# Kernel optimization log

Measured on AMD Instinct MI355X. Metric: run time of the kernel, lower is better.

The kernel has to match this reference:

```python
import jax, jax.numpy as jnp
from jax import lax


D_MODEL = 2048
BATCH = 8
SEQ = 2048
DEPTH = 2

CHUNK = 64
N_MIXERS = 2
GLA_HEADS = 4
GLA_DK = D_MODEL // 2 // GLA_HEADS
GLA_DV = D_MODEL // GLA_HEADS
GLA_GATE_RANK = 16
GLA_TAU = 16.0
GLA_QK = GLA_HEADS * GLA_DK
GLA_IN_COLS = 2 * GLA_QK + 2 * D_MODEL + GLA_GATE_RANK
ATT_HEADS = 16
ATT_HD = D_MODEL // ATT_HEADS
LEFT_CHUNKS = 8
BAND_CHUNKS = LEFT_CHUNKS + 1
BAND = BAND_CHUNKS * CHUNK
REL_CLIP = 256
REL_SIZE = REL_CLIP + CHUNK
D_FF = 4 * D_MODEL
EPS = 1e-6
N_GLA = (DEPTH + 1) // 2
N_ATT = DEPTH // 2


def rmsnorm(x, g):
    xf = x.astype(jnp.float32)
    y = xf * lax.rsqrt(jnp.mean(xf * xf, axis=-1, keepdims=True) + EPS)
    return (y * g.astype(jnp.float32)).astype(x.dtype)


def gla_mixer(h, w_in, w_gate_up, b_gate, g_out, w_out):
    B, S, _ = h.shape
    N = S // CHUNK
    f32 = jnp.float32
    proj = h @ w_in
    q, k, v, r, z = jnp.split(proj, [GLA_QK, 2 * GLA_QK, 2 * GLA_QK + D_MODEL, 2 * GLA_QK + 2 * D_MODEL], axis=-1)
    logit = (z @ w_gate_up + b_gate).astype(f32)
    log_a = jax.nn.log_sigmoid(logit) / GLA_TAU

    def heads(t, d):
        return t.astype(f32).reshape(B, N, CHUNK, GLA_HEADS, d).transpose(0, 1, 3, 2, 4)

    qh = heads(q, GLA_DK) * (GLA_DK ** -0.5)
    kh = heads(k, GLA_DK)
    vh = heads(v, GLA_DV)
    b = jnp.cumsum(heads(log_a, GLA_DK), axis=3)
    b_last = b[:, :, :, -1:, :]
    q_dec = qh * jnp.exp(b)
    k_inv = kh * jnp.exp(-b)
    k_end = kh * jnp.exp(b_last - b)
    chunk_decay = jnp.exp(b_last[:, :, :, 0, :])

    causal = jnp.tril(jnp.ones((CHUNK, CHUNK), dtype=bool))
    A = jnp.where(causal, jnp.einsum('bnhcd,bnhsd->bnhcs', q_dec, k_inv), 0.0)
    o_intra = jnp.einsum('bnhcs,bnhsv->bnhcv', A, vh)

    def step(state, inp):
        q_n, k_n, v_n, dec_n = inp
        o_n = jnp.einsum('bhcd,bhdv->bhcv', q_n, state)
        state = dec_n[..., None] * state + jnp.einsum('bhcd,bhcv->bhdv', k_n, v_n)
        return state, o_n

    s0 = jnp.zeros((B, GLA_HEADS, GLA_DK, GLA_DV), f32)
    mv = lambda t: jnp.moveaxis(t, 1, 0)
    _, o_inter = lax.scan(step, s0, (mv(q_dec), mv(k_end), mv(vh), mv(chunk_decay)))
    o = o_intra + jnp.moveaxis(o_inter, 0, 1)
    o = o.transpose(0, 1, 3, 2, 4).reshape(B, S, GLA_HEADS, GLA_DV)
    o = o * lax.rsqrt(jnp.mean(o * o, axis=-1, keepdims=True) + EPS)
    o = o.reshape(B, S, D_MODEL) * g_out.astype(f32)
    o = o * jax.nn.silu(r.astype(f32))
    return (o.astype(h.dtype) @ w_out).astype(h.dtype)


def chunk_relattn_mixer(h, w_in, g_q, g_k, rel_bias, w_out):
    B, S, _ = h.shape
    N = S // CHUNK
    f32 = jnp.float32
    q, k, v = jnp.split(h @ w_in, 3, axis=-1)
    q = rmsnorm(q.reshape(B, S, ATT_HEADS, ATT_HD), g_q) * (ATT_HD ** -0.5)
    k = rmsnorm(k.reshape(B, S, ATT_HEADS, ATT_HD), g_k)
    v = v.reshape(B, S, ATT_HEADS, ATT_HD)
    pad = LEFT_CHUNKS * CHUNK
    kp = jnp.pad(k, ((0, 0), (pad, 0), (0, 0), (0, 0)))
    vp = jnp.pad(v, ((0, 0), (pad, 0), (0, 0), (0, 0)))
    c_idx = jnp.arange(CHUNK)[:, None]
    m_idx = jnp.arange(BAND)[None, :]
    dist = pad + c_idx - m_idx
    rel_idx = jnp.clip(dist, -(CHUNK - 1), REL_CLIP) + (CHUNK - 1)
    bias = rel_bias[:, rel_idx].astype(f32)
    key_pos = jnp.arange(BAND)
    qc = jnp.moveaxis(q.reshape(B, N, CHUNK, ATT_HEADS, ATT_HD), 1, 0)

    def one_chunk(args):
        q_n, n = args
        k_n = lax.dynamic_slice_in_dim(kp, n * CHUNK, BAND, axis=1)
        v_n = lax.dynamic_slice_in_dim(vp, n * CHUNK, BAND, axis=1)
        s = jnp.einsum('bchd,bmhd->bhcm', q_n, k_n).astype(f32) + bias
        valid = key_pos >= (LEFT_CHUNKS - n) * CHUNK
        s = jnp.where(valid, s, -jnp.inf)
        p = jax.nn.softmax(s, axis=-1)
        return jnp.einsum('bhcm,bmhd->bchd', p.astype(v_n.dtype), v_n)

    out = lax.map(one_chunk, (qc, jnp.arange(N)))
    out = jnp.moveaxis(out, 0, 1).reshape(B, S, D_MODEL)
    return (out @ w_out).astype(h.dtype)


def sqrelu_mlp(h, w_up, w_down):
    return jnp.square(jax.nn.relu(h @ w_up)) @ w_down


def setup_inputs(seed: int = 0) -> dict:
    key = jax.random.key(seed)
    ks = jax.random.split(key, 16)
    f32 = jnp.float32

    def nrm(k, shape, scale):
        return jax.random.normal(k, shape, f32) * scale

    return {
        'x': nrm(ks[0], (BATCH, SEQ, D_MODEL), 1.0),
        'norm_mix_g': 1.0 + nrm(ks[1], (DEPTH, D_MODEL), 0.02),
        'norm_mlp_g': 1.0 + nrm(ks[2], (DEPTH, D_MODEL), 0.02),
        'gla_w_in': nrm(ks[3], (N_GLA, D_MODEL, GLA_IN_COLS), D_MODEL ** -0.5),
        'gla_w_gate_up': nrm(ks[4], (N_GLA, GLA_GATE_RANK, GLA_QK), GLA_GATE_RANK ** -0.5),
        'gla_b_gate': nrm(ks[5], (N_GLA, GLA_QK), 0.1),
        'gla_g_out': 1.0 + nrm(ks[6], (N_GLA, D_MODEL), 0.02),
        'gla_w_out': nrm(ks[7], (N_GLA, D_MODEL, D_MODEL), D_MODEL ** -0.5),
        'att_w_in': nrm(ks[8], (N_ATT, D_MODEL, 3 * D_MODEL), D_MODEL ** -0.5),
        'att_g_q': 1.0 + nrm(ks[9], (N_ATT, ATT_HD), 0.02),
        'att_g_k': 1.0 + nrm(ks[10], (N_ATT, ATT_HD), 0.02),
        'att_rel_bias': nrm(ks[11], (N_ATT, ATT_HEADS, REL_SIZE), 0.2),
        'att_w_out': nrm(ks[12], (N_ATT, D_MODEL, D_MODEL), D_MODEL ** -0.5),
        'mlp_w_up': nrm(ks[13], (DEPTH, D_MODEL, D_FF), D_MODEL ** -0.5),
        'mlp_w_down': nrm(ks[14], (DEPTH, D_FF, D_MODEL), D_FF ** -0.5),
    }


def reference(x, norm_mix_g, norm_mlp_g, gla_w_in, gla_w_gate_up, gla_b_gate, gla_g_out, gla_w_out,
              att_w_in, att_g_q, att_g_k, att_rel_bias, att_w_out, mlp_w_up, mlp_w_down):
    for i in range(DEPTH):
        h = rmsnorm(x, norm_mix_g[i])
        j = i // N_MIXERS
        if i % N_MIXERS == 0:
            mix = gla_mixer(h, gla_w_in[j], gla_w_gate_up[j], gla_b_gate[j], gla_g_out[j], gla_w_out[j])
        else:
            mix = chunk_relattn_mixer(h, att_w_in[j], att_g_q[j], att_g_k[j], att_rel_bias[j], att_w_out[j])
        x = x + mix.astype(x.dtype)
        x = x + sqrelu_mlp(rmsnorm(x, norm_mlp_g[i]), mlp_w_up[i], mlp_w_down[i]).astype(x.dtype)
    return x
```

## Files before the change

### kernel.hip

```cpp
#include <hip/hip_runtime.h>
#include <hip/hip_cooperative_groups.h>
#include <cstdio>
#include <cstdint>
namespace cg = cooperative_groups;

namespace pg8 {
#define PG8_LAS __attribute__((address_space(3)))
typedef unsigned short bf16_t;
typedef short bf16x8 __attribute__((ext_vector_type(8)));
typedef float f32x4 __attribute__((ext_vector_type(4)));
typedef unsigned u32x4 __attribute__((ext_vector_type(4)));
constexpr int BM = 256, BK = 64, HALF = 128, HTB = HALF * BK * 2  , STAGE_BYTES = 8 * HTB, NXCD = 8, WGM = 8;

__host__ __device__ __forceinline__ int lds_byte(int r, int c) { const int st = (r >> 4) * 2 + (c >> 5), rr = r & 15, cc = c & 31, ob = rr * 64 + cc * 2; return st * 1024 + (ob ^ (((ob >> 9) & 1) << 5)); }
__host__ __device__ __forceinline__ void stage_rc(int b, int& R, int& C) { const int st = b / 1024, sb = b % 1024, swz = sb ^ (((sb >> 9) & 1) << 5); R = (st >> 1) * 16 + swz / 64; C = (st & 1) * 32 + (swz % 64) / 2; }
__host__ __device__ __forceinline__ int perm32(int rho) { const int n = rho >> 4, i = rho & 15; return 8 * (i >> 2) + 4 * n + (i & 3); }

struct Unit { int pm, pn; };
struct Gemm { const bf16_t* A; const bf16_t* Bt; int M, N, K; int krev; };

struct StaticOrder {
    int nM, nN, nwg, G, c, wgm;
    __host__ __device__ void init(int M, int N, int G_, int c_, int wgm_ = WGM) { nM = M / BM; nN = N / BM; nwg = nM * nN; G = G_; c = c_; wgm = wgm_; }
    __host__ __device__ bool next(int i, Unit& u) const {
        const long L = (long)i * G + c; if (L >= nwg) return false;
        int wgid = (int)L; { const int q = nwg / NXCD, r = nwg % NXCD, xcd = wgid % NXCD, off = wgid / NXCD; wgid = (xcd < r ? xcd * (q + 1) : r * (q + 1) + (xcd - r) * q) + off; }
        const int nig = wgm * nN, gid = wgid / nig, fm = gid * wgm, gsz = (nM - fm) < wgm ? (nM - fm) : wgm;
        u.pm = fm + ((wgid % nig) % gsz); u.pn = (wgid % nig) / gsz; return true;
    }
    __device__ __forceinline__ void a_ready(const Unit&) const {}
    __device__ __forceinline__ void done(const Unit&) const {}
};

__device__ __forceinline__ unsigned cvt_pk_bf16(float lo, float hi) { unsigned r; asm volatile("v_cvt_pk_bf16_f32 %0, %1, %2" : "=v"(r) : "v"(lo), "v"(hi)); return r; }
typedef float f32x2 __attribute__((ext_vector_type(2)));
typedef unsigned u32x2 __attribute__((ext_vector_type(2)));
template <int ACT> struct EpiBf16S {
    static constexpr bool PERM = true, AFTER_DRAIN = false;
    bf16_t* O; int ldc; const float* ssq;
    __device__ __forceinline__ void operator()(const f32x4 (&acc)[2][2][4][2], const Unit& u, int wr, int wc, int fr, int fq) const {
        const int row0 = u.pm * BM + wr * 64 + fr; const int col0 = u.pn * BM + wc * 32 + 8 * fq;
        float sv[2][4];
#pragma unroll
        for (int ai = 0; ai < 2; ++ai)
#pragma unroll
            for (int m = 0; m < 4; ++m) sv[ai][m] = ssq[row0 + ai * HALF + m * 16];
        asm volatile("" ::: "memory");
#pragma unroll
        for (int ai = 0; ai < 2; ++ai)
#pragma unroll
            for (int m = 0; m < 4; ++m) {
                const int row = row0 + ai * HALF + m * 16;
                const float rs = __builtin_amdgcn_rsqf(sv[ai][m] * (1.0f / 2048.0f) + 1e-6f);
                bf16_t* rowp = O + (size_t)row * ldc + col0;
#pragma unroll
                for (int bj = 0; bj < 2; ++bj) {
                    f32x4 v0 = acc[ai][bj][m][0] * rs, v1 = acc[ai][bj][m][1] * rs;
                    if (ACT == 1) {
#pragma unroll
                        for (int e = 0; e < 4; ++e) { float a = fmaxf(v0[e], 0.f); v0[e] = a * a; float b = fmaxf(v1[e], 0.f); v1[e] = b * b; }
                    }
                    u32x4 w; w.x = cvt_pk_bf16(v0[0], v0[1]); w.y = cvt_pk_bf16(v0[2], v0[3]); w.z = cvt_pk_bf16(v1[0], v1[1]); w.w = cvt_pk_bf16(v1[2], v1[3]);
                    *(u32x4*)(rowp + bj * HALF) = w;
                }
            }
    }
};
struct EpiRes {
    static constexpr bool PERM = false, AFTER_DRAIN = false;
    bf16_t* xb; float* outf; float* ssq; int ldc; int fin;
    __device__ __forceinline__ void operator()(const f32x4 (&acc)[2][2][4][2], const Unit& u, int wr, int wc, int fr, int fq) const {
        const int row0 = u.pm * BM + wr * 64 + fr; const int col0 = u.pn * BM + wc * 32 + 4 * fq;
#pragma unroll
        for (int ai = 0; ai < 2; ++ai) {
            u32x2 bv[4][2][2];
#pragma unroll
            for (int m = 0; m < 4; ++m) { const size_t off = (size_t)(row0 + ai * HALF + m * 16) * ldc + col0;
#pragma unroll
                for (int bj = 0; bj < 2; ++bj)
#pragma unroll
                    for (int n = 0; n < 2; ++n) bv[m][bj][n] = *(const u32x2*)(xb + off + bj * HALF + n * 16); }
            asm volatile("" ::: "memory");
#pragma unroll
            for (int m = 0; m < 4; ++m) {
                const int row = row0 + ai * HALF + m * 16;
                const size_t off = (size_t)row * ldc + col0;
                float s = 0.f;
#pragma unroll
                for (int bj = 0; bj < 2; ++bj)
#pragma unroll
                    for (int n = 0; n < 2; ++n) {
                        const size_t c = off + bj * HALF + n * 16;
                        const u32x2 w0 = bv[m][bj][n];
                        const f32x4 b = {__uint_as_float(w0.x << 16), __uint_as_float(w0.x & 0xffff0000u), __uint_as_float(w0.y << 16), __uint_as_float(w0.y & 0xffff0000u)};
                        const f32x4 o = b + acc[ai][bj][m][n];
                        if (fin) { *(f32x4*)(outf + c) = o; }
                        else { u32x2 w; w.x = cvt_pk_bf16(o[0], o[1]); w.y = cvt_pk_bf16(o[2], o[3]); *(u32x2*)(xb + c) = w;
                               s += (o[0] * o[0] + o[1] * o[1]) + (o[2] * o[2] + o[3] * o[3]); }
                    }
                if (!fin) { s += __shfl_xor(s, 16); s += __shfl_xor(s, 32); if (fq == 0) unsafeAtomicAdd(ssq + row, s); }
            }
            asm volatile("" ::: "memory");
        }
    }
};

template <class Epi, class Sched, bool ALIGN_EPI = false, bool SP2 = false>
__device__ __forceinline__ void gemm_phase(PG8_LAS unsigned char* lds, const Gemm g, const Sched& S, const Epi& E) {
    int tid_ = threadIdx.x; asm volatile("" : "+v"(tid_));
    const int tid = tid_, wid = __builtin_amdgcn_readfirstlane(tid >> 6), lane = tid & 63, wr = wid >> 2, wc = wid & 3, fr = lane & 15, fq = lane >> 4;
    const int K = g.K, nt = K / BK;
    unsigned voffA[2], voffB[2];
#pragma unroll
    for (int i = 0; i < 2; ++i) { int R, C; stage_rc(tid * 16 + i * 8192, R, C); const int Rb = Epi::PERM ? ((R & ~31) + perm32(R & 31)) : R;
        voffA[i] = (unsigned)(R * K + C) * 2u; voffB[i] = (unsigned)(Rb * K + C) * 2u; }
    const long kstep = g.krev ? -(long)(BK * 2) : (long)(BK * 2);
    const size_t kbase = g.krev ? (size_t)(nt - 1) * (size_t)(BK * 2) : (size_t)0;
    const size_t hstep = (size_t)HALF * K * 2;
    const size_t tstep = 2 * hstep;
    const unsigned ldsw = (unsigned)wid * 1024u;
    const int aoff = lds_byte(wr * 64 + fr, fq * 8), boff = lds_byte(wc * 32 + fr, fq * 8);
#define PG8_SA(b, h) (((b) * 2 + (h)) * HTB)
#define PG8_SB(b, h) ((4 + (b) * 2 + (h)) * HTB)
#define PG8_STAGE(bufoff, gbase, voff) do { _Pragma("unroll") for (int _i = 0; _i < 2; ++_i) \
        __builtin_amdgcn_global_load_lds((const unsigned*)((const char*)(gbase) + (voff)[_i]), (PG8_LAS unsigned*)(lds + (bufoff) + ldsw + _i * 8192), 16, 0, 0); } while (0)
#define PG8_LDA(dst, b, h) do { _Pragma("unroll") for (int m = 0; m < 4; ++m) _Pragma("unroll") for (int k = 0; k < 2; ++k) dst[m][k] = *(const PG8_LAS bf16x8*)(lds + PG8_SA(b, h) + aoff + m * 2048 + k * 1024); } while (0)
#define PG8_LDB(dst, b, h) do { _Pragma("unroll") for (int n = 0; n < 2; ++n) _Pragma("unroll") for (int k = 0; k < 2; ++k) dst[n][k] = *(const PG8_LAS bf16x8*)(lds + PG8_SB(b, h) + boff + n * 2048 + k * 1024); } while (0)
#define PG8_MMA(ai, bj, At, Bt) do { __builtin_amdgcn_s_setprio(1); _Pragma("unroll") for (int m = 0; m < 4; ++m) _Pragma("unroll") for (int n = 0; n < 2; ++n) _Pragma("unroll") for (int k = 0; k < 2; ++k) \
        acc[ai][bj][m][n] = __builtin_amdgcn_mfma_f32_16x16x32_bf16(Bt[n][k], At[m][k], acc[ai][bj][m][n], 0, 0, 0); __builtin_amdgcn_s_setprio(0); } while (0)
#define PG8_WAIT_V(n) asm volatile("s_waitcnt vmcnt(" #n ")" ::: "memory")
#define PG8_WAIT_L(n) asm volatile("s_waitcnt lgkmcnt(" #n ")" ::: "memory")
#define PG8_BAR __builtin_amdgcn_s_barrier()
#define PG8_SCHED __builtin_amdgcn_sched_barrier(0)
    Unit cur, nxt; int ui = 0;
    if (!S.next(0, cur)) return;
    f32x4 acc[2][2][4][2];
#pragma unroll
    for (int a = 0; a < 2; ++a)
#pragma unroll
        for (int b = 0; b < 2; ++b)
#pragma unroll
            for (int m = 0; m < 4; ++m)
#pragma unroll
                for (int n = 0; n < 2; ++n) acc[a][b][m][n] = (f32x4){0.f, 0.f, 0.f, 0.f};
    bf16x8 At[4][2], B0[2][2], B1[2][2];
    const char* cA = (const char*)g.A + (size_t)cur.pm * tstep + kbase; const char* cB = (const char*)g.Bt + (size_t)cur.pn * tstep + kbase;
    S.a_ready(cur);
    if constexpr (SP2) {
        PG8_STAGE(PG8_SB(0, 0), cB, voffB); PG8_STAGE(PG8_SB(0, 1), cB + hstep, voffB); PG8_STAGE(PG8_SA(0, 0), cA, voffA); PG8_STAGE(PG8_SA(0, 1), cA + hstep, voffA);
        if (wr == 1) PG8_BAR;
        PG8_WAIT_V(2); PG8_BAR;
        PG8_STAGE(PG8_SB(1, 0), cB + kstep, voffB); PG8_STAGE(PG8_SA(1, 0), cA + kstep, voffA); PG8_STAGE(PG8_SB(1, 1), cB + hstep + kstep, voffB);
        PG8_WAIT_V(6); PG8_BAR;
    } else {
        PG8_STAGE(PG8_SB(0, 0), cB, voffB); PG8_STAGE(PG8_SA(0, 0), cA, voffA); PG8_STAGE(PG8_SB(0, 1), cB + hstep, voffB); PG8_STAGE(PG8_SA(0, 1), cA + hstep, voffA);
        if (wr == 1) PG8_BAR;
        PG8_WAIT_V(4); PG8_BAR;
        PG8_STAGE(PG8_SB(1, 0), cB + kstep, voffB); PG8_STAGE(PG8_SA(1, 0), cA + kstep, voffA); PG8_STAGE(PG8_SB(1, 1), cB + hstep + kstep, voffB);
        PG8_WAIT_V(6); PG8_BAR;
    }
    for (;;) {
        const bool has_next = S.next(ui + 1, nxt);
        const char* nA = has_next ? (const char*)g.A + (size_t)nxt.pm * tstep + kbase : cA; const char* nB = has_next ? (const char*)g.Bt + (size_t)nxt.pn * tstep + kbase : cB;
        for (int t = 0; t < nt; t += 2) {
            const bool last = (t == nt - 2);
            const char* a1 = cA + (long)(t + 1) * kstep;
            const char* a2 = last ? nA : cA + (long)(t + 2) * kstep; const char* b2 = last ? nB : cB + (long)(t + 2) * kstep;
            const char* a3 = a2 + kstep; const char* b3 = b2 + kstep;
            if (last && has_next) S.a_ready(nxt);
            if constexpr (SP2) {
            PG8_LDB(B0, 0, 0); PG8_LDB(B1, 0, 1); PG8_SCHED; PG8_LDA(At, 0, 0); PG8_STAGE(PG8_SA(1, 1), a1 + hstep, voffA);
            PG8_WAIT_V(8); PG8_WAIT_L(0); PG8_BAR; PG8_MMA(0, 0, At, B0); PG8_MMA(0, 1, At, B1); PG8_BAR; PG8_SCHED;
            PG8_LDA(At, 0, 1); PG8_STAGE(PG8_SB(0, 0), b2, voffB); PG8_STAGE(PG8_SB(0, 1), b2 + hstep, voffB); PG8_STAGE(PG8_SA(0, 0), a2, voffA);
            PG8_WAIT_V(8); PG8_WAIT_L(0); PG8_BAR; PG8_MMA(1, 0, At, B0); PG8_MMA(1, 1, At, B1); PG8_BAR; PG8_SCHED;
            PG8_LDB(B0, 1, 0); PG8_LDB(B1, 1, 1); PG8_SCHED; PG8_LDA(At, 1, 0); PG8_STAGE(PG8_SA(0, 1), a2 + hstep, voffA);
            PG8_WAIT_V(8); PG8_WAIT_L(0); PG8_BAR; PG8_MMA(0, 0, At, B0); PG8_MMA(0, 1, At, B1); PG8_BAR; PG8_SCHED;
            PG8_LDA(At, 1, 1); PG8_STAGE(PG8_SB(1, 0), b3, voffB); PG8_STAGE(PG8_SB(1, 1), b3 + hstep, voffB); PG8_STAGE(PG8_SA(1, 0), a3, voffA);
            PG8_WAIT_V(8); PG8_WAIT_L(0); PG8_BAR; PG8_MMA(1, 0, At, B0); PG8_MMA(1, 1, At, B1); PG8_BAR; PG8_SCHED;
            } else {
            PG8_LDB(B0, 0, 0); PG8_SCHED; PG8_LDA(At, 0, 0); PG8_STAGE(PG8_SA(1, 1), a1 + hstep, voffA);
            PG8_WAIT_L(8); PG8_BAR; PG8_WAIT_L(0); PG8_MMA(0, 0, At, B0); PG8_BAR; PG8_SCHED;
            PG8_LDB(B1, 0, 1); PG8_STAGE(PG8_SB(0, 0), b2, voffB);
            PG8_BAR; PG8_WAIT_L(0); PG8_MMA(0, 1, At, B1); PG8_BAR;
            PG8_LDA(At, 0, 1); PG8_STAGE(PG8_SA(0, 0), a2, voffA);
            PG8_BAR; PG8_WAIT_L(0); PG8_MMA(1, 0, At, B0); PG8_BAR; PG8_SCHED;
            PG8_STAGE(PG8_SB(0, 1), b2 + hstep, voffB);
            PG8_WAIT_V(6); PG8_BAR; PG8_MMA(1, 1, At, B1); PG8_BAR;
            PG8_LDB(B0, 1, 0); PG8_SCHED; PG8_LDA(At, 1, 0); PG8_STAGE(PG8_SA(0, 1), a2 + hstep, voffA);
            PG8_WAIT_L(8); PG8_BAR; PG8_WAIT_L(0); PG8_MMA(0, 0, At, B0); PG8_BAR; PG8_SCHED;
            PG8_LDB(B1, 1, 1); PG8_STAGE(PG8_SB(1, 0), b3, voffB);
            PG8_BAR; PG8_WAIT_L(0); PG8_MMA(0, 1, At, B1); PG8_BAR;
            PG8_LDA(At, 1, 1); PG8_STAGE(PG8_SA(1, 0), a3, voffA);
            PG8_BAR; PG8_WAIT_L(0); PG8_MMA(1, 0, At, B0); PG8_BAR; PG8_SCHED;
            PG8_STAGE(PG8_SB(1, 1), b3 + hstep, voffB);
            PG8_WAIT_V(6); PG8_BAR; PG8_MMA(1, 1, At, B1); PG8_BAR;
            }
        }
        if constexpr (ALIGN_EPI) { if (wr == 0) PG8_BAR; }
        if constexpr (!Epi::AFTER_DRAIN) { E(acc, cur, wr, wc, fr, fq);
#ifdef REP_EPI
            if constexpr (Epi::PERM) { asm volatile("" ::: "memory"); E(acc, cur, wr, wc, fr, fq); }
#endif
            S.done(cur); }
        if (!has_next) break;
#pragma unroll
        for (int a = 0; a < 2; ++a)
#pragma unroll
            for (int b = 0; b < 2; ++b)
#pragma unroll
                for (int m = 0; m < 4; ++m)
#pragma unroll
                    for (int n = 0; n < 2; ++n) acc[a][b][m][n] = (f32x4){0.f, 0.f, 0.f, 0.f};
        cur = nxt; cA = nA; cB = nB; ++ui;
        if constexpr (ALIGN_EPI) { if (wr == 1) PG8_BAR; }
    }
    PG8_WAIT_V(0);
    if constexpr (!ALIGN_EPI) { if (wr == 0) PG8_BAR; }
    PG8_BAR;
    if constexpr (Epi::AFTER_DRAIN) { E.fused(acc, cur, wr, wc, fr, fq, lds, wid, lane); S.done(cur); }
#undef PG8_SA
#undef PG8_SB
#undef PG8_STAGE
#undef PG8_LDA
#undef PG8_LDB
#undef PG8_MMA
#undef PG8_WAIT_V
#undef PG8_WAIT_L
#undef PG8_BAR
#undef PG8_SCHED
}
}

#define LAS __attribute__((address_space(3)))
typedef unsigned short bf16;
typedef unsigned v4u __attribute__((ext_vector_type(4)));
typedef unsigned v2u __attribute__((ext_vector_type(2)));
typedef float f32x4 __attribute__((ext_vector_type(4)));
typedef float f32x2 __attribute__((ext_vector_type(2)));
typedef short bf16x8 __attribute__((ext_vector_type(8)));
typedef short s16x4 __attribute__((ext_vector_type(4)));
typedef short v4i16_t __attribute__((ext_vector_type(4)));
typedef __bf16 bf16x2_t __attribute__((ext_vector_type(2)));

constexpr int M_TOK = 16384, DM = 2048, FF = 8192, NPROJ = 6144, GLA_LD = 6160;
constexpr float EPS = 1e-6f, LOG2E = 1.4426950408889634f;
constexpr size_t MiB = 1u << 20;
constexpr size_t WS_SSQ = 0;
constexpr size_t WS_HSSQ = 256 * 1024;
constexpr size_t WS_WZT = 512 * 1024;
constexpr size_t WS_QK0 = 576 * 1024;
constexpr size_t WS_BAR = 704 * 1024;
constexpr size_t WS_DEC = 1 * MiB;
constexpr size_t WS_WIN = 4 * MiB, WS_WO = 28 * MiB, WS_WUP = 36 * MiB, WS_WDN = 68 * MiB;
constexpr size_t WS_XB = 100 * MiB;
constexpr size_t WS_U = 164 * MiB;
constexpr size_t WS_PROJ = 164 * MiB;
constexpr size_t WS_OG = 356 * MiB;
constexpr size_t WS_HPART = 420 * MiB;
constexpr size_t WS_END = 428 * MiB;
constexpr int LDS_BYTES = 147456;

#define LDS_WAIT() asm volatile("s_waitcnt lgkmcnt(0)" ::: "memory")
#define LBAR() do { asm volatile("s_waitcnt lgkmcnt(0)" ::: "memory"); __builtin_amdgcn_s_barrier(); asm volatile("" ::: "memory"); } while (0)

__device__ __forceinline__ unsigned pk2(float lo, float hi) { f32x2 v = {lo, hi}; bf16x2_t b = __builtin_convertvector(v, bf16x2_t); return __builtin_bit_cast(unsigned, b); }
__device__ __forceinline__ unsigned short f2bf(float f) { return (unsigned short)(pk2(f, 0.f) & 0xffffu); }
__device__ __forceinline__ float bflo(unsigned u) { return __uint_as_float(u << 16); }
__device__ __forceinline__ float bfhi(unsigned u) { return __uint_as_float(u & 0xffff0000u); }
__device__ __forceinline__ float wave_sum(float v) {
#pragma unroll
    for (int o = 1; o < 64; o <<= 1) v += __shfl_xor(v, o);
    return v;
}
__device__ __forceinline__ float dpp_sum16(float v) {
    v += __int_as_float(__builtin_amdgcn_update_dpp(0, __float_as_int(v), 0xB1, 0xF, 0xF, false));
    v += __int_as_float(__builtin_amdgcn_update_dpp(0, __float_as_int(v), 0x4E, 0xF, 0xF, false));
    v += __int_as_float(__builtin_amdgcn_update_dpp(0, __float_as_int(v), 0x141, 0xF, 0xF, false));
    v += __int_as_float(__builtin_amdgcn_update_dpp(0, __float_as_int(v), 0x140, 0xF, 0xF, false));
    return v;
}
__device__ __forceinline__ float xrow_sum(float v) {
    auto a = __builtin_amdgcn_permlane16_swap(__float_as_uint(v), __float_as_uint(v), false, false);
    v = __uint_as_float(a[0]) + __uint_as_float(a[1]);
    auto b = __builtin_amdgcn_permlane32_swap(__float_as_uint(v), __float_as_uint(v), false, false);
    return __uint_as_float(b[0]) + __uint_as_float(b[1]);
}
__device__ __forceinline__ float xrow_max(float v) {
    auto a = __builtin_amdgcn_permlane16_swap(__float_as_uint(v), __float_as_uint(v), false, false);
    v = fmaxf(__uint_as_float(a[0]), __uint_as_float(a[1]));
    auto b = __builtin_amdgcn_permlane32_swap(__float_as_uint(v), __float_as_uint(v), false, false);
    return fmaxf(__uint_as_float(b[0]), __uint_as_float(b[1]));
}
__device__ __forceinline__ s16x4 tr_read(const LAS unsigned char* p) { return __builtin_bit_cast(s16x4, __builtin_amdgcn_ds_read_tr16_b64_v4i16((LAS v4i16_t*)p)); }
__device__ __forceinline__ bf16x8 cat8(s16x4 a, s16x4 b) { return (bf16x8){a[0], a[1], a[2], a[3], b[0], b[1], b[2], b[3]}; }
__device__ __forceinline__ bf16x8 pack8(f32x4 a, f32x4 b) { v4u w; w.x = pk2(a[0], a[1]); w.y = pk2(a[2], a[3]); w.z = pk2(b[0], b[1]); w.w = pk2(b[2], b[3]); return __builtin_bit_cast(bf16x8, w); }
#define MFMA16(a, b, c) __builtin_amdgcn_mfma_f32_16x16x32_bf16((a), (b), (c), 0, 0, 0)

struct ConvTile { const float* src; const float* gk; bf16* dst; int ldw, K; };
__device__ __forceinline__ ConvTile conv_tile(int t, const float* Win, int ldwin, const float* gmix, const float* Wo, const float* Wup, const float* gmlp, const float* Wdn, unsigned char* ws) {
    constexpr int T_IN = 16 * 48, T_O = 16 * 16, T_UP = 16 * 64;
    ConvTile c;
    if (t < T_IN) { const int kb = t / 48, nb = t % 48; c.src = Win + (size_t)(128 * kb) * ldwin + 128 * nb; c.gk = gmix + 128 * kb; c.dst = (bf16*)(ws + WS_WIN) + (size_t)(128 * nb) * 2048 + 128 * kb; c.ldw = ldwin; c.K = 2048; return c; }
    t -= T_IN;
    if (t < T_O) { const int kb = t / 16, nb = t % 16; c.src = Wo + (size_t)(128 * kb) * 2048 + 128 * nb; c.gk = nullptr; c.dst = (bf16*)(ws + WS_WO) + (size_t)(128 * nb) * 2048 + 128 * kb; c.ldw = 2048; c.K = 2048; return c; }
    t -= T_O;
    if (t < T_UP) { const int kb = t / 64, nb = t % 64; c.src = Wup + (size_t)(128 * kb) * 8192 + 128 * nb; c.gk = gmlp + 128 * kb; c.dst = (bf16*)(ws + WS_WUP) + (size_t)(128 * nb) * 2048 + 128 * kb; c.ldw = 8192; c.K = 2048; return c; }
    t -= T_UP;
    { const int kb = t / 16, nb = t % 16; c.src = Wdn + (size_t)(128 * kb) * 2048 + 128 * nb; c.gk = nullptr; c.dst = (bf16*)(ws + WS_WDN) + (size_t)(128 * nb) * 8192 + 128 * kb; c.ldw = 2048; c.K = 8192; return c; }
}
__device__ __forceinline__ void convert_weights(const float* Win, int ldwin, const float* gmix, const float* Wo, const float* Wup, const float* gmlp, const float* Wdn,
                                                unsigned char* ws, LAS unsigned char* lds, int tid, int G) {
    asm volatile("" : "+v"(tid));
    constexpr int NT = 16 * 48 + 16 * 16 + 16 * 64 + 64 * 16;
    LAS float* scr = (LAS float*)lds;
    const int lr = tid >> 5, lc = (tid & 31) * 4;
    const int oc = tid & 15, on = tid >> 4;
    f32x4 r[8]; float gv[8];
    int t = blockIdx.x;
    if (t < NT) { const ConvTile c = conv_tile(t, Win, ldwin, gmix, Wo, Wup, gmlp, Wdn, ws);
#pragma unroll
        for (int i = 0; i < 8; ++i) { r[i] = __builtin_nontemporal_load((const f32x4*)(c.src + (size_t)(lr + 16 * i) * c.ldw + lc)); gv[i] = c.gk ? c.gk[lr + 16 * i] : 1.f; } }
    for (; t < NT; t += G) {
        const ConvTile c = conv_tile(t, Win, ldwin, gmix, Wo, Wup, gmlp, Wdn, ws);
        __syncthreads();
#pragma unroll
        for (int i = 0; i < 8; ++i) { LAS float* p = scr + (lr + 16 * i) * 129 + lc; p[0] = r[i][0] * gv[i]; p[1] = r[i][1] * gv[i]; p[2] = r[i][2] * gv[i]; p[3] = r[i][3] * gv[i]; }
        __syncthreads();
        if (t + G < NT) { const ConvTile cn = conv_tile(t + G, Win, ldwin, gmix, Wo, Wup, gmlp, Wdn, ws);
#pragma unroll
            for (int i = 0; i < 8; ++i) { r[i] = __builtin_nontemporal_load((const f32x4*)(cn.src + (size_t)(lr + 16 * i) * cn.ldw + lc)); gv[i] = cn.gk ? cn.gk[lr + 16 * i] : 1.f; } }
#pragma unroll
        for (int i = 0; i < 4; ++i) { const int n = on + 32 * i; const LAS float* sp = scr + (8 * oc) * 129 + n;
            v4u o; o.x = pk2(sp[0 * 129], sp[1 * 129]); o.y = pk2(sp[2 * 129], sp[3 * 129]); o.z = pk2(sp[4 * 129], sp[5 * 129]); o.w = pk2(sp[6 * 129], sp[7 * 129]);
            *(v4u*)(c.dst + (size_t)n * c.K + 8 * oc) = o; }
    }
    __syncthreads();
}

__device__ __forceinline__ float log_sigmoid(float x) { return fminf(x, 0.f) - __logf(1.f + __expf(-fabsf(x))); }
__device__ __forceinline__ void gla_prep(LAS unsigned char* lds, const bf16* xb, const bf16* WzT, const float* ssq0, const float* Wg, const float* bg, bf16* proj, float* dec,
                                         int tid, int lane, int w) {
    asm volatile("" : "+v"(tid), "+v"(lane)); asm volatile("" : "+s"(w));
    LAS float* zp = (LAS float*)lds;
    LAS float* zs = (LAS float*)(lds + 32768);
    const int g = lane >> 4, i16 = lane & 15;
    for (int unit = blockIdx.x; unit < 256; unit += gridDim.x) {
        const int tok0 = unit * 64;
        f32x4 za[4];
#pragma unroll
        for (int mt = 0; mt < 4; ++mt) za[mt] = (f32x4){0.f, 0.f, 0.f, 0.f};
#pragma unroll
        for (int ks = 0; ks < 8; ++ks) {
            const int k = w * 256 + ks * 32 + g * 8;
            const bf16x8 bf = *(const bf16x8*)(WzT + i16 * 2048 + k);
#pragma unroll
            for (int mt = 0; mt < 4; ++mt) { const bf16x8 af = *(const bf16x8*)(xb + (size_t)(tok0 + mt * 16 + i16) * 2048 + k); za[mt] = MFMA16(af, bf, za[mt]); }
        }
#pragma unroll
        for (int mt = 0; mt < 4; ++mt)
#pragma unroll
            for (int j = 0; j < 4; ++j) zp[(w * 64 + mt * 16 + 4 * g + j) * 16 + i16] = za[mt][j];
        __syncthreads();
#pragma unroll
        for (int e = 0; e < 2; ++e) { const int idx = tid + 512 * e, row = idx >> 4; float s = 0.f;
#pragma unroll
            for (int ww = 0; ww < 8; ++ww) s += zp[ww * 1024 + idx];
            zs[idx] = s * __builtin_amdgcn_rsqf(ssq0[tok0 + row] * (1.0f / 2048.0f) + EPS); }
        __syncthreads();
        const int c0 = 2 * tid;
        float wg0[16], wg1[16];
#pragma unroll
        for (int j = 0; j < 16; ++j) { const f32x2 t = *(const f32x2*)(Wg + j * 1024 + c0); wg0[j] = t.x; wg1[j] = t.y; }
        const f32x2 bgv = *(const f32x2*)(bg + c0);
        float b0 = 0.f, b1 = 0.f;
        unsigned* qp = (unsigned*)(proj + (size_t)tok0 * NPROJ + c0);
        unsigned q2[8], k2[8], q2n[8], k2n[8];
#pragma unroll
        for (int u = 0; u < 8; ++u) { const unsigned* p = qp + (size_t)u * (NPROJ / 2); q2[u] = p[0]; k2[u] = p[512]; }
        for (int t0 = 0; t0 < 64; t0 += 8) {
            if (t0 + 8 < 64) {
#pragma unroll
                for (int u = 0; u < 8; ++u) { const unsigned* p = qp + (size_t)(t0 + 8 + u) * (NPROJ / 2); q2n[u] = p[0]; k2n[u] = p[512]; }
            }
            asm volatile("" ::: "memory");
#pragma unroll
            for (int u = 0; u < 8; ++u) {
                const int t = t0 + u;
                float l0 = bgv.x, l1 = bgv.y;
#pragma unroll
                for (int j4 = 0; j4 < 4; ++j4) { const f32x4 z = *(const LAS f32x4*)(zs + t * 16 + j4 * 4);
#pragma unroll
                    for (int e = 0; e < 4; ++e) { l0 += z[e] * wg0[j4 * 4 + e]; l1 += z[e] * wg1[j4 * 4 + e]; } }
                b0 += log_sigmoid(l0) * (1.0f / 16.0f); b1 += log_sigmoid(l1) * (1.0f / 16.0f);
                unsigned* p = qp + (size_t)t * (NPROJ / 2);
                const float e0 = __expf(b0), e1 = __expf(b1), i0 = __expf(-b0), i1 = __expf(-b1);
                p[0] = pk2(bflo(q2[u]) * 0.0625f * e0, bfhi(q2[u]) * 0.0625f * e1);
                p[512] = pk2(bflo(k2[u]) * i0, bfhi(k2[u]) * i1);
            }
            asm volatile("" ::: "memory");
#pragma unroll
            for (int u = 0; u < 8; ++u) { q2[u] = q2n[u]; k2[u] = k2n[u]; }
        }
        *(f32x2*)(dec + (size_t)unit * 1024 + c0) = (f32x2){__expf(b0), __expf(b1)};
        __syncthreads();
    }
}

__device__ __forceinline__ void gla_scan(LAS unsigned char* lds, const bf16* proj, const float* dec, const float* qk0, bf16* og, float* hssq, int tid, int lane, int w) {
    asm volatile("" : "+v"(tid), "+v"(lane)); asm volatile("" : "+s"(w));
    constexpr int QS = 528, VS = 144, XS = 272;
    constexpr int QD = 0, KI = 33792, VV = 67584, AB = 76800, XO = 86016, DC = 103424;
    const int g = lane >> 4, i16 = lane & 15, dvt = w & 3, half = w >> 2;
    for (int unit = blockIdx.x; unit < 256; unit += gridDim.x) {
        const int xcd = unit & 7, uidx = unit >> 3, bh = xcd * 4 + (uidx >> 3), b = bh >> 2, h = bh & 3, js = uidx & 7;
        f32x4 S[8];
#pragma unroll
        for (int i = 0; i < 8; ++i) S[i] = (f32x4){0.f, 0.f, 0.f, 0.f};
        { float a00; const f32x4 q4 = *(const f32x4*)(qk0 + b * 2048 + h * 256 + lane * 4), k4 = *(const f32x4*)(qk0 + b * 2048 + 1024 + h * 256 + lane * 4);
          a00 = wave_sum((q4[0] * k4[0] + q4[1] * k4[1]) + (q4[2] * k4[2] + q4[3] * k4[3])) * 0.0625f;
          if (tid == 0) *(LAS float*)(lds + DC + 1024) = a00; }
        const int lrow = tid >> 5, lch = tid & 31, vrow = tid >> 3, vch = tid & 7;
        const bf16* pq = proj + (size_t)(b * 2048 + lrow) * NPROJ + h * 256 + lch * 8;
        const bf16* pv = proj + (size_t)(b * 2048 + vrow) * NPROJ + 2048 + h * 512 + js * 64 + vch * 8;
        const float* pd = dec + (size_t)(b * 32) * 1024 + h * 256 + (tid & 255);
        f32x4 ofin[4];
#pragma unroll
        for (int ct = 0; ct < 4; ++ct) ofin[ct] = (f32x4){0.f, 0.f, 0.f, 0.f};
#define SCAN_FLUSH(NP) do { const int tokb = b * 2048 + (NP) * 64; \
            _Pragma("unroll") for (int ct = 0; ct < 4; ++ct) _Pragma("unroll") for (int j = 0; j < 4; ++j) { \
                const int c = ct * 16 + 4 * g + j; const float v = ofin[ct][j]; \
                og[(size_t)(tokb + c) * DM + h * 512 + js * 64 + dvt * 16 + i16] = f2bf(v); \
                const float s = dpp_sum16(v * v); \
                if (i16 == 0) hssq[((size_t)(tokb + c) * 4 + h) * 32 + js * 4 + dvt] = s; } } while (0)
        v4u rq[4], rk[4], rv; float rd;
#pragma unroll
        for (int i = 0; i < 4; ++i) { rq[i] = *(const v4u*)(pq + (size_t)(16 * i) * NPROJ); rk[i] = *(const v4u*)(pq + (size_t)(16 * i) * NPROJ + 1024); }
        rv = *(const v4u*)pv; rd = pd[0];
        for (int n = 0; n < 32; ++n) {
            LBAR();
#pragma unroll
            for (int i = 0; i < 4; ++i) { *(LAS v4u*)(lds + QD + (lrow + 16 * i) * QS + lch * 16) = rq[i]; *(LAS v4u*)(lds + KI + (lrow + 16 * i) * QS + lch * 16) = rk[i]; }
            *(LAS v4u*)(lds + VV + vrow * VS + vch * 16) = rv;
            if (tid < 256) *(LAS float*)(lds + DC + tid * 4) = rd;
            LBAR();
            if (n + 1 < 32) {
                const size_t adv = (size_t)(n + 1) * 64 * NPROJ;
#pragma unroll
                for (int i = 0; i < 4; ++i) { rq[i] = *(const v4u*)(pq + adv + (size_t)(16 * i) * NPROJ); rk[i] = *(const v4u*)(pq + adv + (size_t)(16 * i) * NPROJ + 1024); }
                rv = *(const v4u*)(pv + adv); rd = pd[(n + 1) * 1024];
            }
            if (half == 0 && n > 0) { SCAN_FLUSH(n - 1); }
            {
                const int ct = w >> 1;
#pragma unroll
                for (int tt = 0; tt < 2; ++tt) {
                    const int st = (w & 1) * 2 + tt;
                    f32x4 a = (f32x4){0.f, 0.f, 0.f, 0.f};
                    if (st <= ct) {
                        bf16x8 af[8], bfr[8];
#pragma unroll
                        for (int ks = 0; ks < 8; ++ks) {
                            af[ks] = *(const LAS bf16x8*)(lds + QD + (ct * 16 + i16) * QS + ks * 64 + g * 16);
                            bfr[ks] = *(const LAS bf16x8*)(lds + KI + (st * 16 + i16) * QS + ks * 64 + g * 16);
                        }
                        asm volatile("" ::: "memory");
#pragma unroll
                        for (int ks = 0; ks < 8; ++ks) a = MFMA16(af[ks], bfr[ks], a);
                    }
#pragma unroll
                    for (int j = 0; j < 4; ++j) { const int c = ct * 16 + 4 * g + j, s = st * 16 + i16; float v = (s <= c) ? a[j] : 0.f;
                        if (n == 0 && c == 0 && s == 0) v = *(const LAS float*)(lds + DC + 1024);
                        *(LAS unsigned short*)(lds + AB + c * VS + s * 2) = f2bf(v); }
                }
            }
            f32x4 o[4];
#pragma unroll
            for (int ct = 0; ct < 4; ++ct) o[ct] = (f32x4){0.f, 0.f, 0.f, 0.f};
            {
                s16x4 qlo[4][4], qhi[4][4];
#pragma unroll
                for (int p = 0; p < 4; ++p) {
                    const int dkA = (half * 8 + 2 * p) * 16 + 4 * g;
#pragma unroll
                    for (int ct = 0; ct < 4; ++ct) {
                        qlo[p][ct] = *(const LAS s16x4*)(lds + QD + (ct * 16 + i16) * QS + dkA * 2);
                        qhi[p][ct] = *(const LAS s16x4*)(lds + QD + (ct * 16 + i16) * QS + (dkA + 16) * 2);
                    }
                }
                asm volatile("" ::: "memory");
#pragma unroll
                for (int p = 0; p < 4; ++p) {
                    const bf16x8 sf = pack8(S[2 * p], S[2 * p + 1]);
#pragma unroll
                    for (int ct = 0; ct < 4; ++ct) o[ct] = MFMA16(cat8(qlo[p][ct], qhi[p][ct]), sf, o[ct]);
                }
            }
            LBAR();
            bf16x8 vf0, vf1;
            { const LAS unsigned char* va = lds + VV + (8 * g + (i16 >> 2)) * VS + (dvt * 16 + 4 * (i16 & 3)) * 2;
              vf0 = cat8(tr_read(va), tr_read(va + 4 * VS)); vf1 = cat8(tr_read(va + 32 * VS), tr_read(va + 36 * VS)); }
            { const bf16x8 vh = half ? vf1 : vf0; bf16x8 af[4];
#pragma unroll
// ... 266 lines not shown
}

__device__ __forceinline__ void xcd_barrier(const XcdBarrier& b) {
    asm volatile("s_waitcnt vmcnt(0)" ::: "memory");
    __syncthreads();
    if (threadIdx.x == 0) {
        unsigned* bar = b.bar;
        __builtin_amdgcn_s_waitcnt(0);
        unsigned nloc = b.st[0], nx = b.st[1];
        if (nloc == 0u) { xcd_barrier_complete(bar, b.x, nloc, nx); b.st[0] = nloc; b.st[1] = nx; }
        const unsigned old = xb_add(&bar[XB_XSUB(b.x)], 1u);
        const unsigned gen = old / nloc;
        if (old + 1u == (gen + 1u) * nloc) {
            __builtin_amdgcn_fence(__ATOMIC_RELEASE, "agent");
            asm volatile("s_waitcnt vmcnt(0)" ::: "memory");
            const unsigned og = xb_add(&bar[XB_TOP], 1u);
            const unsigned tg = og / nx;
            if (og + 1u == (tg + 1u) * nx) xb_add(&bar[XB_TOPGEN], 1u);
            else XB_SPIN(xb_ld(&bar[XB_TOPGEN]) == tg, bar);
            __builtin_amdgcn_fence(__ATOMIC_ACQUIRE, "agent");
            xb_add(&bar[XB_XGEN(b.x)], 1u);
            asm volatile("s_waitcnt vmcnt(0)" ::: "memory");
        } else {
            XB_SPIN(xb_ld(&bar[XB_XGEN(b.x)]) == gen, bar);
            __builtin_amdgcn_fence(__ATOMIC_ACQUIRE, "agent");
            asm volatile("s_waitcnt vmcnt(0)" ::: "memory");
        }
    }
    __syncthreads();
}

struct Args { const float* in[15]; float* out; unsigned char* ws; };
typedef const __attribute__((address_space(4))) unsigned char* kptr_t;
__device__ __forceinline__ kptr_t kfresh(kptr_t p) { asm volatile("" : "+s"(p)); return p; }
#define KIN(i) (*(const float* const __attribute__((address_space(4)))*)(kfresh(kargp) + 8 * (i)))
#define KOUT() ((float*)*(const float* const __attribute__((address_space(4)))*)(kfresh(kargp) + 120))
#define KWS() ((unsigned char*)*(const float* const __attribute__((address_space(4)))*)(kfresh(kargp) + 128))
__global__ void __launch_bounds__(512, 2) mega_fwd(Args args) {
    extern __shared__ __attribute__((aligned(16))) unsigned char lds_raw[];
    cg::grid_group grid = cg::this_grid();
    LAS unsigned char* lds = (LAS unsigned char*)lds_raw;
    const kptr_t kargp = (kptr_t)__builtin_amdgcn_kernarg_segment_ptr();
#define PHASE_IDS() int tid = threadIdx.x; asm volatile("" : "+v"(tid)); const int lane = tid & 63, wave = __builtin_amdgcn_readfirstlane(tid >> 6); \
    const int gw = blockIdx.x * 8 + wave, gtid = blockIdx.x * 512 + tid; (void)lane; (void)wave; (void)gw; (void)gtid;
    if (threadIdx.x < 4) ((volatile LAS unsigned*)(lds + 140000))[threadIdx.x] = 0u;
    __syncthreads();
    const XcdBarrier xbar = xcd_barrier_post((unsigned*)(KWS() + WS_BAR), (volatile LAS unsigned*)(lds + 140000));
#define GSYNC() xcd_barrier(xbar)
    const int G = gridDim.x, NGW = G * 8, nthr = G * 512;

#pragma unroll
    for (int L = 0; L < 2; ++L) {
        if (L == 0) {
            PHASE_IDS()
            unsigned char* ws = KWS();
            const float* Win = KIN(3); const float* gm = KIN(1); const float* x = KIN(0);
#ifdef REP_CONV
            int reps = 2; asm volatile("" : "+s"(reps));
            for (int rep = 0; rep < reps; ++rep)
#endif
            convert_weights(Win, GLA_LD, gm, KIN(7), KIN(13), KIN(2), KIN(14), ws, lds, tid, G);
            bf16* WzT = (bf16*)(ws + WS_WZT); float* ssq = (float*)(ws + WS_SSQ); float* hssq = (float*)(ws + WS_HSSQ); bf16* xb = (bf16*)(ws + WS_XB);
            for (int i = gtid; i < 16 * 2048; i += nthr) { const int j = i >> 11, k = i & 2047; WzT[j * 2048 + k] = f2bf(Win[(size_t)k * GLA_LD + 6144 + j] * gm[k]); }
            for (int i = gtid; i < 3 * 16384; i += nthr) ssq[16384 + i] = 0.f;
            for (int i = gtid; i < 4 * 16384; i += nthr) hssq[i] = 0.f;
            for (int m = gw; m < M_TOK; m += 2 * NGW) {
                const int m2 = m + NGW;
                const f32x4* xr = (const f32x4*)(x + (size_t)m * DM) + lane; const f32x4* xr2 = (const f32x4*)(x + (size_t)m2 * DM) + lane;
                f32x4 v[8], v2[8]; float s = 0.f, s2 = 0.f;
#pragma unroll
                for (int j = 0; j < 8; ++j) v[j] = __builtin_nontemporal_load(xr + 64 * j);
#pragma unroll
                for (int j = 0; j < 8; ++j) v2[j] = __builtin_nontemporal_load(xr2 + 64 * j);
#pragma unroll
                for (int j = 0; j < 8; ++j) { s += (v[j].x * v[j].x + v[j].y * v[j].y) + (v[j].z * v[j].z + v[j].w * v[j].w); s2 += (v2[j].x * v2[j].x + v2[j].y * v2[j].y) + (v2[j].z * v2[j].z + v2[j].w * v2[j].w); }
                s = wave_sum(s); s2 = wave_sum(s2); if (lane == 0) { ssq[m] = s; ssq[m2] = s2; }
                unsigned long long* o8 = (unsigned long long*)(xb + (size_t)m * DM) + lane; unsigned long long* o82 = (unsigned long long*)(xb + (size_t)m2 * DM) + lane;
#pragma unroll
                for (int j = 0; j < 8; ++j) { o8[64 * j] = (unsigned long long)pk2(v[j].x, v[j].y) | ((unsigned long long)pk2(v[j].z, v[j].w) << 32);
                                              o82[64 * j] = (unsigned long long)pk2(v2[j].x, v2[j].y) | ((unsigned long long)pk2(v2[j].z, v2[j].w) << 32); }
            }
            __syncthreads();
            for (int u = blockIdx.x; u < 256; u += G) {
                const int b = u >> 5, cgp = u & 31;
                LAS float* xs = (LAS float*)lds; LAS float* part = (LAS float*)(lds + 8192); LAS float* red = (LAS float*)(lds + 12288);
                const float* xr = x + (size_t)b * 2048 * DM;
                float s = 0.f;
                for (int i = tid; i < 2048; i += 512) { const float v = xr[i]; s += v * v; xs[i] = v * gm[i]; }
                s = wave_sum(s); if (lane == 0) red[wave] = s;
                __syncthreads();
                float tot = 0.f;
#pragma unroll
                for (int ww = 0; ww < 8; ++ww) tot += red[ww];
                const float rstd = __builtin_amdgcn_rsqf(tot * (1.0f / 2048.0f) + EPS);
                const int col = cgp * 64 + lane;
                float acc = 0.f;
#pragma unroll 32
                for (int k = wave * 256; k < wave * 256 + 256; ++k) acc += xs[k] * Win[(size_t)k * GLA_LD + col];
                part[wave * 64 + lane] = acc;
                __syncthreads();
                if (wave == 0) { float t2 = 0.f;
#pragma unroll
                    for (int ww = 0; ww < 8; ++ww) t2 += part[ww * 64 + lane];
                    ((float*)(ws + WS_QK0))[b * 2048 + col] = t2 * rstd; }
                __syncthreads();
            }
        } else {
            PHASE_IDS()
            convert_weights(KIN(8), NPROJ, KIN(1) + DM, KIN(12), KIN(13) + (size_t)DM * FF, KIN(2) + DM, KIN(14) + (size_t)FF * DM, KWS(), lds, tid, G);
        }
        __syncthreads();
        if (G > 0x3fffffff) grid.sync();
        GSYNC();
#ifdef REP_SYNC
        for (int rep = 0; rep < 5; ++rep) GSYNC();
#endif
        {
            unsigned char* ws = KWS();
            pg8::Gemm gm{(const bf16*)(ws + WS_XB), (const bf16*)(ws + WS_WIN), M_TOK, NPROJ, DM}; pg8::StaticOrder S; S.init(M_TOK, NPROJ, G, (int)blockIdx.x);
            pg8::EpiBf16S<0> E{(bf16*)(ws + WS_PROJ), NPROJ, (const float*)(ws + WS_SSQ) + (L == 0 ? 0 : 2 * 16384)};
#ifdef REP_INPROJ
            int reps = 2; asm volatile("" : "+s"(reps));
            for (int rep = 0; rep < reps; ++rep)
#endif
            pg8::gemm_phase<pg8::EpiBf16S<0>, pg8::StaticOrder, true, true>(lds, gm, S, E);
        }
        GSYNC();
        if (L == 0) {
            { PHASE_IDS() unsigned char* ws = KWS();
              gla_prep(lds, (const bf16*)(ws + WS_XB), (const bf16*)(ws + WS_WZT), (const float*)(ws + WS_SSQ), KIN(4), KIN(5), (bf16*)(ws + WS_PROJ), (float*)(ws + WS_DEC), tid, lane, wave);
            }
            GSYNC();
            { PHASE_IDS() unsigned char* ws = KWS();
#ifdef REP_SCAN
              int reps = 2; asm volatile("" : "+s"(reps));
              for (int rep = 0; rep < reps; ++rep)
              gla_scan(lds, (const bf16*)(ws + WS_PROJ), (const float*)(ws + WS_DEC), (const float*)(ws + WS_QK0), (bf16*)(ws + WS_OG), (float*)(ws + (rep == 0 ? WS_HPART : WS_END)), tid, lane, wave);
#else
              gla_scan(lds, (const bf16*)(ws + WS_PROJ), (const float*)(ws + WS_DEC), (const float*)(ws + WS_QK0), (bf16*)(ws + WS_OG), (float*)(ws + WS_HPART), tid, lane, wave);
#endif
            }
            GSYNC();
            { PHASE_IDS() unsigned char* ws = KWS();
              gla_finalize((bf16*)(ws + WS_OG), (const bf16*)(ws + WS_PROJ), (const float*)(ws + WS_HPART), KIN(6), gtid, nthr);
            }
        } else {
            PHASE_IDS()
            unsigned char* ws = KWS();
#ifdef REP_ATTN
            int reps = 2; asm volatile("" : "+s"(reps));
            for (int rep = 0; rep < reps; ++rep)
#endif
            attn_phase(lds, (const bf16*)(ws + WS_PROJ), KIN(9), KIN(10), KIN(11), (bf16*)(ws + WS_OG), tid, lane, wave);
        }
        __syncthreads();
        GSYNC();
        {
            unsigned char* ws = KWS(); float* out = KOUT();
            pg8::Gemm gm{(const bf16*)(ws + WS_OG), (const bf16*)(ws + WS_WO), M_TOK, DM, DM}; pg8::StaticOrder S; S.init(M_TOK, DM, G, (int)blockIdx.x);
            pg8::EpiRes E{(bf16*)(ws + WS_XB), out, (float*)(ws + WS_SSQ) + (L == 0 ? 1 : 3) * 16384, DM, 0};
            pg8::gemm_phase<pg8::EpiRes, pg8::StaticOrder, false, true>(lds, gm, S, E);
        }
        GSYNC();
        {
            unsigned char* ws = KWS();
            pg8::Gemm gm{(const bf16*)(ws + WS_XB), (const bf16*)(ws + WS_WUP), M_TOK, FF, DM}; pg8::StaticOrder S; S.init(M_TOK, FF, G, (int)blockIdx.x);
            pg8::EpiBf16S<1> E{(bf16*)(ws + WS_U), FF, (const float*)(ws + WS_SSQ) + (L == 0 ? 1 : 3) * 16384};
#ifdef REP_UP
            int reps = 2; asm volatile("" : "+s"(reps));
            for (int rep = 0; rep < reps; ++rep)
#endif
            pg8::gemm_phase<pg8::EpiBf16S<1>, pg8::StaticOrder, true, true>(lds, gm, S, E);
        }
        GSYNC();
        {
            unsigned char* ws = KWS(); float* out = KOUT();
            pg8::Gemm gm{(const bf16*)(ws + WS_U), (const bf16*)(ws + WS_WDN), M_TOK, DM, FF, 1}; pg8::StaticOrder S; S.init(M_TOK, DM, G, (int)blockIdx.x, 4);
            pg8::EpiRes E{(bf16*)(ws + WS_XB), out, (float*)(ws + WS_SSQ) + 2 * 16384, DM, L == 0 ? 0 : 1};
            pg8::gemm_phase<pg8::EpiRes, pg8::StaticOrder, false, true>(lds, gm, S, E);
        }
        if (L == 0) GSYNC();
    }
}

extern "C" void kernel_launch(void* const* d_in, const int* in_sizes, int n_in, void* d_out, int out_size, void* d_ws, size_t ws_size, hipStream_t stream) {
    static int grid = 0;
    if (grid == 0) {
        if (n_in != 15 || out_size != M_TOK * DM || ws_size < WS_END) { fprintf(stderr, "kernel_launch: unexpected shapes (n_in %d, out %d, ws %zu)\n", n_in, out_size, ws_size); grid = -1; return; }
        int dev = 0, cus = 0, per_cu = 0;
        (void)hipGetDevice(&dev);
        (void)hipDeviceGetAttribute(&cus, hipDeviceAttributeMultiprocessorCount, dev);
        (void)hipFuncSetAttribute((const void*)mega_fwd, hipFuncAttributeMaxDynamicSharedMemorySize, LDS_BYTES);
        (void)hipOccupancyMaxActiveBlocksPerMultiprocessor(&per_cu, (const void*)mega_fwd, 512, LDS_BYTES);
        if (per_cu < 1) per_cu = 1;
        if (cus < 1) cus = 256;
        (void)hipGetLastError();
        grid = cus * per_cu;
    }
    if (grid < 0) return;
    if (hipMemsetAsync((char*)d_ws + WS_BAR, 0, 16384, stream) != hipSuccess) { fprintf(stderr, "kernel_launch: memset failed\n"); return; }
    Args a{};
    for (int i = 0; i < 15; ++i) a.in[i] = (const float*)d_in[i];
    a.out = (float*)d_out; a.ws = (unsigned char*)d_ws;
    void* kargs[] = {&a};
    hipError_t e = hipLaunchCooperativeKernel((const void*)mega_fwd, dim3(grid), dim3(512), kargs, LDS_BYTES, stream);
    if (e != hipSuccess) fprintf(stderr, "cooperative launch failed: %s (grid %d)\n", hipGetErrorString(e), grid);
}
```

Before: 3.286 ms.

## Split first-token GLA projection across K slices and drop reversed-K GEMM traversal

The small projection of the first token per batch now splits its 2048-long reduction into 8 K slices of 256. Each wave writes a partial row to a new workspace buffer, with no in-block reduction and no per-block RMS computation. The scan phase sums the 8 partials and applies the RMS normalisation using a precomputed sum of squares, so the work spreads over more blocks and loses two barriers. The GEMM's optional reversed-K order, previously used for the down projection, is removed so every GEMM walks K forward, which may change cache reuse between consecutive phases.

```diff
diff --git a/kernel.hip b/kernel.hip
--- a/kernel.hip
+++ b/kernel.hip
@@ -17,7 +17,7 @@
 __host__ __device__ __forceinline__ int perm32(int rho) { const int n = rho >> 4, i = rho & 15; return 8 * (i >> 2) + 4 * n + (i & 3); }
 
 struct Unit { int pm, pn; };
-struct Gemm { const bf16_t* A; const bf16_t* Bt; int M, N, K; int krev; };
+struct Gemm { const bf16_t* A; const bf16_t* Bt; int M, N, K; };
 
 struct StaticOrder {
     int nM, nN, nwg, G, c, wgm;
@@ -114,8 +114,7 @@
 #pragma unroll
     for (int i = 0; i < 2; ++i) { int R, C; stage_rc(tid * 16 + i * 8192, R, C); const int Rb = Epi::PERM ? ((R & ~31) + perm32(R & 31)) : R;
         voffA[i] = (unsigned)(R * K + C) * 2u; voffB[i] = (unsigned)(Rb * K + C) * 2u; }
-    const long kstep = g.krev ? -(long)(BK * 2) : (long)(BK * 2);
-    const size_t kbase = g.krev ? (size_t)(nt - 1) * (size_t)(BK * 2) : (size_t)0;
+    const size_t kstep = (size_t)(BK * 2);
     const size_t hstep = (size_t)HALF * K * 2;
     const size_t tstep = 2 * hstep;
     const unsigned ldsw = (unsigned)wid * 1024u;
@@ -144,7 +143,7 @@
 #pragma unroll
                 for (int n = 0; n < 2; ++n) acc[a][b][m][n] = (f32x4){0.f, 0.f, 0.f, 0.f};
     bf16x8 At[4][2], B0[2][2], B1[2][2];
-    const char* cA = (const char*)g.A + (size_t)cur.pm * tstep + kbase; const char* cB = (const char*)g.Bt + (size_t)cur.pn * tstep + kbase;
+    const char* cA = (const char*)g.A + (size_t)cur.pm * tstep; const char* cB = (const char*)g.Bt + (size_t)cur.pn * tstep;
     S.a_ready(cur);
     if constexpr (SP2) {
         PG8_STAGE(PG8_SB(0, 0), cB, voffB); PG8_STAGE(PG8_SB(0, 1), cB + hstep, voffB); PG8_STAGE(PG8_SA(0, 0), cA, voffA); PG8_STAGE(PG8_SA(0, 1), cA + hstep, voffA);
@@ -161,11 +160,11 @@
     }
     for (;;) {
         const bool has_next = S.next(ui + 1, nxt);
-        const char* nA = has_next ? (const char*)g.A + (size_t)nxt.pm * tstep + kbase : cA; const char* nB = has_next ? (const char*)g.Bt + (size_t)nxt.pn * tstep + kbase : cB;
+        const char* nA = has_next ? (const char*)g.A + (size_t)nxt.pm * tstep : cA; const char* nB = has_next ? (const char*)g.Bt + (size_t)nxt.pn * tstep : cB;
         for (int t = 0; t < nt; t += 2) {
             const bool last = (t == nt - 2);
-            const char* a1 = cA + (long)(t + 1) * kstep;
-            const char* a2 = last ? nA : cA + (long)(t + 2) * kstep; const char* b2 = last ? nB : cB + (long)(t + 2) * kstep;
+            const char* a1 = cA + (size_t)(t + 1) * kstep;
+            const char* a2 = last ? nA : cA + (size_t)(t + 2) * kstep; const char* b2 = last ? nB : cB + (size_t)(t + 2) * kstep;
             const char* a3 = a2 + kstep; const char* b3 = b2 + kstep;
             if (last && has_next) S.a_ready(nxt);
             if constexpr (SP2) {
@@ -251,6 +250,7 @@
 constexpr size_t WS_QK0 = 576 * 1024;
 constexpr size_t WS_BAR = 704 * 1024;
 constexpr size_t WS_DEC = 1 * MiB;
+constexpr size_t WS_QK0P = 2 * MiB;
 constexpr size_t WS_WIN = 4 * MiB, WS_WO = 28 * MiB, WS_WUP = 36 * MiB, WS_WDN = 68 * MiB;
 constexpr size_t WS_XB = 100 * MiB;
 constexpr size_t WS_U = 164 * MiB;
@@ -406,7 +406,7 @@
     }
 }
 
-__device__ __forceinline__ void gla_scan(LAS unsigned char* lds, const bf16* proj, const float* dec, const float* qk0, bf16* og, float* hssq, int tid, int lane, int w) {
+__device__ __forceinline__ void gla_scan(LAS unsigned char* lds, const bf16* proj, const float* dec, const float* qk0, const float* ssq0, bf16* og, float* hssq, int tid, int lane, int w) {
     asm volatile("" : "+v"(tid), "+v"(lane)); asm volatile("" : "+s"(w));
     constexpr int QS = 528, VS = 144, XS = 272;
     constexpr int QD = 0, KI = 33792, VV = 67584, AB = 76800, XO = 86016, DC = 103424;
@@ -416,8 +416,11 @@
         f32x4 S[8];
 #pragma unroll
         for (int i = 0; i < 8; ++i) S[i] = (f32x4){0.f, 0.f, 0.f, 0.f};
-        { float a00; const f32x4 q4 = *(const f32x4*)(qk0 + b * 2048 + h * 256 + lane * 4), k4 = *(const f32x4*)(qk0 + b * 2048 + 1024 + h * 256 + lane * 4);
-          a00 = wave_sum((q4[0] * k4[0] + q4[1] * k4[1]) + (q4[2] * k4[2] + q4[3] * k4[3])) * 0.0625f;
+        { float a00; f32x4 q4 = (f32x4){0.f, 0.f, 0.f, 0.f}, k4 = (f32x4){0.f, 0.f, 0.f, 0.f};
+#pragma unroll
+          for (int kq = 0; kq < 8; ++kq) { q4 = q4 + *(const f32x4*)(qk0 + (size_t)(kq * 8 + b) * 2048 + h * 256 + lane * 4); k4 = k4 + *(const f32x4*)(qk0 + (size_t)(kq * 8 + b) * 2048 + 1024 + h * 256 + lane * 4); }
+          const float r2 = 1.0f / (ssq0[b * 2048] * (1.0f / 2048.0f) + EPS);
+          a00 = wave_sum((q4[0] * k4[0] + q4[1] * k4[1]) + (q4[2] * k4[2] + q4[3] * k4[3])) * 0.0625f * r2;
           if (tid == 0) *(LAS float*)(lds + DC + 1024) = a00; }
         const int lrow = tid >> 5, lch = tid & 31, vrow = tid >> 3, vch = tid & 7;
         const bf16* pq = proj + (size_t)(b * 2048 + lrow) * NPROJ + h * 256 + lch * 8;
@@ -850,27 +853,16 @@
             }
             __syncthreads();
             for (int u = blockIdx.x; u < 256; u += G) {
-                const int b = u >> 5, cgp = u & 31;
-                LAS float* xs = (LAS float*)lds; LAS float* part = (LAS float*)(lds + 8192); LAS float* red = (LAS float*)(lds + 12288);
-                const float* xr = x + (size_t)b * 2048 * DM;
-                float s = 0.f;
-                for (int i = tid; i < 2048; i += 512) { const float v = xr[i]; s += v * v; xs[i] = v * gm[i]; }
-                s = wave_sum(s); if (lane == 0) red[wave] = s;
+                const int cgp = u & 31, kq = u >> 5;
+                LAS float* xs = (LAS float*)lds;
+                for (int i = tid; i < 2048; i += 512) { const int bb = i >> 8, kk = i & 255; xs[i] = x[(size_t)bb * 2048 * DM + kq * 256 + kk] * gm[kq * 256 + kk]; }
                 __syncthreads();
-                float tot = 0.f;
-#pragma unroll
-                for (int ww = 0; ww < 8; ++ww) tot += red[ww];
-                const float rstd = __builtin_amdgcn_rsqf(tot * (1.0f / 2048.0f) + EPS);
                 const int col = cgp * 64 + lane;
+                const float* wp = Win + (size_t)(kq * 256) * GLA_LD + col;
                 float acc = 0.f;
 #pragma unroll 32
-                for (int k = wave * 256; k < wave * 256 + 256; ++k) acc += xs[k] * Win[(size_t)k * GLA_LD + col];
-                part[wave * 64 + lane] = acc;
-                __syncthreads();
-                if (wave == 0) { float t2 = 0.f;
-#pragma unroll
-                    for (int ww = 0; ww < 8; ++ww) t2 += part[ww * 64 + lane];
-                    ((float*)(ws + WS_QK0))[b * 2048 + col] = t2 * rstd; }
+                for (int k = 0; k < 256; ++k) acc += xs[wave * 256 + k] * wp[(size_t)k * GLA_LD];
+                ((float*)(ws + WS_QK0P))[(size_t)(kq * 8 + wave) * 2048 + col] = acc;
                 __syncthreads();
             }
         } else {
@@ -903,9 +895,9 @@
 #ifdef REP_SCAN
               int reps = 2; asm volatile("" : "+s"(reps));
               for (int rep = 0; rep < reps; ++rep)
-              gla_scan(lds, (const bf16*)(ws + WS_PROJ), (const float*)(ws + WS_DEC), (const float*)(ws + WS_QK0), (bf16*)(ws + WS_OG), (float*)(ws + (rep == 0 ? WS_HPART : WS_END)), tid, lane, wave);
+              gla_scan(lds, (const bf16*)(ws + WS_PROJ), (const float*)(ws + WS_DEC), (const float*)(ws + WS_QK0P), (const float*)(ws + WS_SSQ), (bf16*)(ws + WS_OG), (float*)(ws + (rep == 0 ? WS_HPART : WS_END)), tid, lane, wave);
 #else
-              gla_scan(lds, (const bf16*)(ws + WS_PROJ), (const float*)(ws + WS_DEC), (const float*)(ws + WS_QK0), (bf16*)(ws + WS_OG), (float*)(ws + WS_HPART), tid, lane, wave);
+              gla_scan(lds, (const bf16*)(ws + WS_PROJ), (const float*)(ws + WS_DEC), (const float*)(ws + WS_QK0P), (const float*)(ws + WS_SSQ), (bf16*)(ws + WS_OG), (float*)(ws + WS_HPART), tid, lane, wave);
 #endif
             }
             GSYNC();
@@ -943,7 +935,7 @@
         GSYNC();
         {
             unsigned char* ws = KWS(); float* out = KOUT();
-            pg8::Gemm gm{(const bf16*)(ws + WS_U), (const bf16*)(ws + WS_WDN), M_TOK, DM, FF, 1}; pg8::StaticOrder S; S.init(M_TOK, DM, G, (int)blockIdx.x, 4);
+            pg8::Gemm gm{(const bf16*)(ws + WS_U), (const bf16*)(ws + WS_WDN), M_TOK, DM, FF}; pg8::StaticOrder S; S.init(M_TOK, DM, G, (int)blockIdx.x, 4);
             pg8::EpiRes E{(bf16*)(ws + WS_XB), out, (float*)(ws + WS_SSQ) + 2 * 16384, DM, L == 0 ? 0 : 1};
             pg8::gemm_phase<pg8::EpiRes, pg8::StaticOrder, false, true>(lds, gm, S, E);
         }
```

Result: no change. 3.264 ms, median of 2 (-0.7%).
